# Kernel tuning notes

Measured on AMD Instinct MI355X. Metric: run time of the kernel, lower is better.

Reference implementation:

```python
import math
import jax, jax.numpy as jnp
from jax import lax
import numpy as np

D_MODEL = 1024
BATCH = 32
SEQ = 256
DEPTH = 4
DEC_BATCH = 4
DEC_SEQ = 2048
PAST_LEN = 512

GRID_W = 64
NA_HEADS = 8
NA_DH = 64
NA_ROWS = 8
NA_COLS = 16
NA_QCOL_BLOCK = 16
NA_KCOL_BLOCK = 32
DIFF_HEADS = 4
DIFF_DH = 64
RET_HEADS = 8
RET_DH = 64
RET_CHUNK = 128
LRU_WIDTH = 512
LRU_BLOCKS = 8
LRU_CONV = 4
LRU_C = 8.0
N_BRANCH = 4
BRANCH_W = 512
D_FF = 4 * D_MODEL
ROPE_BASE = 10000.0
QUERY_BLOCK = 128
EPS = 1e-6
NEG_INF = -1e30

NA_W = NA_HEADS * NA_DH
DIFF_QK_W = 2 * DIFF_HEADS * DIFF_DH
DIFF_V_W = DIFF_HEADS * 2 * DIFF_DH
RET_W = RET_HEADS * RET_DH
IN_WIDTHS = (NA_W, NA_W, NA_W, DIFF_QK_W, DIFF_QK_W, DIFF_V_W, RET_W, RET_W, RET_W, RET_W, LRU_WIDTH, LRU_WIDTH, N_BRANCH * D_MODEL)
IN_WIDTH = sum(IN_WIDTHS)


def rmsnorm(x, g):
    xf = x.astype(jnp.float32)
    y = xf * lax.rsqrt(jnp.mean(jnp.square(xf), axis=-1, keepdims=True) + EPS)
    return (y * g.astype(jnp.float32)).astype(x.dtype)


def modulation(cond, ada_w, ada_b):
    m = jax.nn.silu(cond) @ ada_w + ada_b
    return [part[:, None, :] for part in jnp.split(m, 6, axis=-1)]


def split_cols(z):
    outs = []
    start = 0
    for w in IN_WIDTHS:
        outs.append(z[..., start:start + w])
        start += w
    return outs


def split_heads(z, n_heads):
    b, t, _ = z.shape
    return z.reshape(b, t, n_heads, -1).transpose(0, 2, 1, 3)


def merge_heads(z):
    b, h, t, d = z.shape
    return z.transpose(0, 2, 1, 3).reshape(b, t, h * d)


def diff_qk_heads(z):
    b, t, _ = z.shape
    return z.reshape(b, t, 2, DIFF_HEADS, DIFF_DH).transpose(0, 2, 3, 1, 4)


def axial_angles(n, dim):
    t = jnp.arange(n)
    quarter = dim // 4
    inv = ROPE_BASE ** (-jnp.arange(quarter, dtype=jnp.float32) / quarter)
    ang_r = (t // GRID_W).astype(jnp.float32)[:, None] * inv
    ang_c = (t % GRID_W).astype(jnp.float32)[:, None] * inv
    return ang_r, ang_c


def rotate(x, ang):
    x1, x2 = jnp.split(x, 2, axis=-1)
    cos = jnp.cos(ang).astype(x.dtype)
    sin = jnp.sin(ang).astype(x.dtype)
    return jnp.concatenate([x1 * cos - x2 * sin, x2 * cos + x1 * sin], axis=-1)


def axial_rope(x, ang_r, ang_c):
    xr, xc = jnp.split(x, 2, axis=-1)
    return jnp.concatenate([rotate(xr, ang_r), rotate(xc, ang_c)], axis=-1)


def dense_attention(q, k, v):
    b, h, nq, d = q.shape
    nb = nq // QUERY_BLOCK
    scale = d ** -0.5
    qb = q.reshape(b, h, nb, QUERY_BLOCK, d).transpose(2, 0, 1, 3, 4)

    def one_block(qi):
        s = jnp.einsum('bhqd,bhkd->bhqk', qi, k).astype(jnp.float32) * scale
        p = jax.nn.softmax(s, axis=-1).astype(v.dtype)
        return jnp.einsum('bhqk,bhkd->bhqd', p, v)

    o = lax.map(one_block, qb)
    return o.transpose(1, 2, 0, 3, 4).reshape(b, h, nq, d)


def diff_attention(q, k, v, lam):
    b, _, h, nq, d = q.shape
    nb = nq // QUERY_BLOCK
    scale = d ** -0.5
    qb = q.reshape(b, 2, h, nb, QUERY_BLOCK, d).transpose(3, 0, 1, 2, 4, 5)

    def one_block(qi):
        s = jnp.einsum('bchqd,bchkd->bchqk', qi, k).astype(jnp.float32) * scale
        p = jax.nn.softmax(s, axis=-1)
        a = (p[:, 0] - lam * p[:, 1]).astype(v.dtype)
        return jnp.einsum('bhqk,bhkd->bhqd', a, v)

    o = lax.map(one_block, qb)
    return o.transpose(1, 2, 0, 3, 4).reshape(b, h, nq, v.shape[-1])


def neighbourhood_attention(q, k, v, k_ctx, v_ctx, rpb):
    b, h, n, d = q.shape
    rows = n // GRID_W
    kr = min(NA_ROWS, rows)
    ncb = GRID_W // NA_QCOL_BLOCK
    nloc = kr * NA_KCOL_BLOCK
    scale = d ** -0.5
    qcol = np.arange(GRID_W).reshape(ncb, NA_QCOL_BLOCK)
    kc0 = np.clip(np.arange(ncb) * NA_QCOL_BLOCK - NA_COLS // 2, 0, GRID_W - NA_KCOL_BLOCK)
    kcol = kc0[:, None] + np.arange(NA_KCOL_BLOCK)[None, :]
    cstart = np.clip(qcol - NA_COLS // 2, 0, GRID_W - NA_COLS)
    col_ok = jnp.asarray((kcol[:, None, :] >= cstart[:, :, None]) & (kcol[:, None, :] < cstart[:, :, None] + NA_COLS))
    dc_idx = np.clip(kcol[:, None, :] - qcol[:, :, None] + NA_COLS - 1, 0, 2 * NA_COLS - 2)
    bias_cols = rpb[:, :, dc_idx]
    kg = k.reshape(b, h, rows, GRID_W, d)
    vg = v.reshape(b, h, rows, GRID_W, d)
    qg = q.reshape(b, h, rows, ncb, NA_QCOL_BLOCK, d).transpose(2, 0, 1, 3, 4, 5)

    def one_row(args):
        r, qr = args
        rs = jnp.clip(r - kr // 2, 0, rows - kr)
        k_win = lax.dynamic_slice_in_dim(kg, rs, kr, axis=2)[:, :, :, kcol].transpose(0, 1, 3, 2, 4, 5)
        v_win = lax.dynamic_slice_in_dim(vg, rs, kr, axis=2)[:, :, :, kcol].transpose(0, 1, 3, 2, 4, 5)
        dr = rs + jnp.arange(kr) - r + NA_ROWS - 1
        bias = bias_cols[:, dr].transpose(0, 2, 3, 1, 4).astype(jnp.float32)
        s_loc = jnp.einsum('bhjqd,bhjikd->bhjqik', qr, k_win).astype(jnp.float32) * scale + bias
        s_loc = jnp.where(col_ok[:, :, None, :], s_loc, NEG_INF)
        s_ctx = jnp.einsum('bhjqd,bhpd->bhjqp', qr, k_ctx).astype(jnp.float32) * scale
        s = jnp.concatenate([s_loc.reshape(b, h, ncb, NA_QCOL_BLOCK, nloc), s_ctx], axis=-1)
        p = jax.nn.softmax(s, axis=-1).astype(v.dtype)
        o_loc = jnp.einsum('bhjqn,bhjnd->bhjqd', p[..., :nloc], v_win.reshape(b, h, ncb, nloc, d))
        o_ctx = jnp.einsum('bhjqp,bhpd->bhjqd', p[..., nloc:], v_ctx)
        return o_loc + o_ctx

    o = lax.map(one_row, (jnp.arange(rows), qg))
    return o.transpose(1, 2, 0, 3, 4, 5).reshape(b, h, n, d)


def retention_chunkwise(q, k, v, log_g, s0, include_diag):
    b, h, t, _ = q.shape
    dv = v.shape[-1]
    nc = t // RET_CHUNK
    f32 = jnp.float32
    pos = jnp.arange(RET_CHUNK, dtype=f32)
    rel = pos[:, None] - pos[None, :]
    mask = rel >= 0 if include_diag else rel > 0
    lg = log_g.astype(f32)
    dmat = jnp.where(mask, jnp.exp(jnp.where(mask, rel, 0.0) * lg[:, None, None]), 0.0)
    xi = jnp.exp((pos + 1.0) * lg[:, None])[..., None]
    zeta = jnp.exp((RET_CHUNK - 1.0 - pos) * lg[:, None])[..., None]
    g_chunk = jnp.exp(RET_CHUNK * lg)[:, None, None]

    def chunks(z):
        return z.astype(f32).reshape(b, h, nc, RET_CHUNK, -1).transpose(2, 0, 1, 3, 4)

    def step(s, qkv):
        qc, kc, vc = qkv
        inner = jnp.einsum('bhnd,bhmd->bhnm', qc, kc) * dmat
        o = jnp.einsum('bhnm,bhme->bhne', inner, vc) + jnp.einsum('bhnd,bhde->bhne', qc, s) * xi
        s = g_chunk * s + jnp.einsum('bhmd,bhme->bhde', kc * zeta, vc)
        return s, o

    s_fin, o = lax.scan(step, s0.astype(f32), (chunks(q), chunks(k), chunks(v)))
    return o.transpose(1, 2, 0, 3, 4).reshape(b, h, t, dv), s_fin


def retention_bidir(q, k, v, lg_f, lg_b, s_f0, s_b0):
    o_f, s_f = retention_chunkwise(q, k, v, lg_f, s_f0, True)
    o_b, s_b = retention_chunkwise(q[:, :, ::-1], k[:, :, ::-1], v[:, :, ::-1], lg_b, s_b0, False)
    return o_f + o_b[:, :, ::-1], s_f, s_b


def centred_dwconv(x, w, bias):
    ch = x.shape[-1]
    y = lax.conv_general_dilated(x, w[:, None, :].astype(x.dtype), window_strides=(1,),
                                 padding=[((LRU_CONV - 1) // 2, LRU_CONV // 2)],
                                 dimension_numbers=('NWC', 'WIO', 'NWC'), feature_group_count=ch)
    return y + bias


def rglru_gates(x, wa, ba, wx, bx, lam):
    b, t, w = x.shape
    xf = x.astype(jnp.float32)
    xb = xf.reshape(b, t, LRU_BLOCKS, -1)
    r = jax.nn.sigmoid(jnp.einsum('btnd,nde->btne', xb, wa.astype(jnp.float32)).reshape(b, t, w) + ba.astype(jnp.float32))
    i = jax.nn.sigmoid(jnp.einsum('btnd,nde->btne', xb, wx.astype(jnp.float32)).reshape(b, t, w) + bx.astype(jnp.float32))
    log_a = -LRU_C * r * jax.nn.softplus(-lam.astype(jnp.float32))
    a = jnp.exp(log_a)
    u = jnp.sqrt(-jnp.expm1(2.0 * log_a)) * (i * xf)
    return a, u


def linear_scan(a, u, h0):
    u = u.at[:, 0].add(a[:, 0] * h0.astype(jnp.float32))

    def combine(left, right):
        a_l, u_l = left
        a_r, u_r = right
        return a_l * a_r, a_r * u_l + u_r

    _, hs = lax.associative_scan(combine, (a, u), axis=1)
    return hs


def rglru_bidir(x, p_fwd, p_bwd, h_f0, h_b0):
    a, u = rglru_gates(x, *p_fwd)
    h_f = linear_scan(a, u, h_f0)
    a, u = rglru_gates(x[:, ::-1], *p_bwd)
    h_b = linear_scan(a, u, h_b0)
    return h_f + h_b[:, ::-1], h_f[:, -1], h_b[:, -1]


def merge_branches(ys, gate_logits, w_branch, w_out):
    y = jnp.stack(ys, axis=-2)
    proj = jnp.einsum('btkw,kwd->btkd', y, w_branch)
    g = jax.nn.sigmoid(gate_logits.reshape(gate_logits.shape[:-1] + (N_BRANCH, D_MODEL)))
    return jnp.sum(g * proj, axis=-2) @ w_out


# ... rest of the reference not shown
```

## Files before the change

### kernel.hip

```cpp
#include <hip/hip_runtime.h>
#include <hip/hip_cooperative_groups.h>
#include <cstdio>
namespace cg = cooperative_groups;

#ifndef ONE_LAUNCH
#define ONE_LAUNCH 1
#endif

typedef unsigned short bf16_t;
using bf16x8 = __attribute__((ext_vector_type(8))) short;
using bf16x4 = __attribute__((ext_vector_type(4))) short;
using f32x4 = __attribute__((ext_vector_type(4))) float;
using u32x4 = __attribute__((ext_vector_type(4))) unsigned;
#define DI __device__ __forceinline__
#define MFMA16(a, b, c) __builtin_amdgcn_mfma_f32_16x16x32_bf16((a), (b), (c), 0, 0, 0)

struct P {
  const float* in[44];
  float* out;
  char* ws;
};

constexpr int D = 1024, NCTX = 8192;
constexpr int ZLD = 4160;
// ... 119 lines not shown
#pragma unroll
      for (int mi = 0; mi < 4; ++mi)
#pragma unroll
        for (int ni = 0; ni < NI; ++ni) acc[mi][ni] = MFMA16(bfr[ni], af[mi], acc[mi][ni]);
    }
    __builtin_amdgcn_sched_barrier(0);
    if (more) {
      char* db = smem + ((kt + 1) & 1) * GEMM_BUF_BYTES;
#pragma unroll
      for (int i = 0; i < 4; ++i) *(u32x4*)(db + soff + i * 4096) = ra[i];
#pragma unroll
      for (int i = 0; i < NI; ++i) *(u32x4*)(db + 16384 + soff + i * 4096) = rb[i];
    }
    __syncthreads();
  }
}

DI void zero_acc(f32x4 (&acc)[4][4]) {
#pragma unroll
  for (int mi = 0; mi < 4; ++mi)
#pragma unroll
    for (int ni = 0; ni < 4; ++ni) acc[mi][ni] = f32x4{0.f, 0.f, 0.f, 0.f};
}
DI bool tile_sched(int iter, int tmt, int ntn, int& tm, int& tn) {
  const int G = gridDim.x, b = blockIdx.x;
  if ((G & 63) == 0 && (ntn & 7) == 0 && (tmt & 7) == 0) {
    const int groups = G >> 6, xg = b % groups, j = b / groups;
    const int srows = tmt >> 3;
    const int s = iter * groups + xg, nsuper = srows * (ntn >> 3);
    if (s >= nsuper) return false;
    tm = (s % srows) * 8 + (j & 7);
    tn = (s / srows) * 8 + (j >> 3);
    return true;
  }
  const int id = b + iter * G;
  if (id >= tmt * ntn) return false;
  tm = id % tmt;
  tn = id / tmt;
  return true;
}

constexpr int G2_STAGE = 24576;
DI void zero_acc2(f32x4 (&acc)[8][4]) {
#pragma unroll
  for (int mi = 0; mi < 8; ++mi)
#pragma unroll
    for (int ni = 0; ni < 4; ++ni) acc[mi][ni] = f32x4{0.f, 0.f, 0.f, 0.f};
}
DI void gemm2_mainloop(const bf16_t* __restrict__ A, int lda, const bf16_t* __restrict__ Bt, int ldb, int K, int row0,
                       int col0, char* smem, f32x4 (&acc)[8][4]) {
  const int tid = otid(), lane = tid & 63, wid = tid >> 6;
  const int wm = wid >> 1, wn = wid & 1, fr = lane & 15, fq = lane >> 4;
  const int c4 = tid & 3, srow = tid >> 2;
  const int soff = (srow >> 4) * 1024 + swz_off(srow & 15, c4);
  const bf16_t* Ag = A + (size_t)(row0 + srow) * lda + c4 * 8;
  const bf16_t* Bg = Bt + (size_t)(col0 + srow) * ldb + c4 * 8;
  const int aoff = wm * 8192 + swz_off(fr, fq);
  const int boff = 16384 + wn * 4096 + swz_off(fr, fq);
  u32x4 ra[4], rb[2];
#pragma unroll
  for (int i = 0; i < 4; ++i) ra[i] = *(const u32x4*)(Ag + (size_t)(i * 64) * lda);
#pragma unroll
  for (int i = 0; i < 2; ++i) rb[i] = *(const u32x4*)(Bg + (size_t)(i * 64) * ldb);
#pragma unroll
  for (int i = 0; i < 4; ++i) *(u32x4*)(smem + soff + i * 4096) = ra[i];
#pragma unroll
  for (int i = 0; i < 2; ++i) *(u32x4*)(smem + 16384 + soff + i * 4096) = rb[i];
  __syncthreads();
  const int nk = K >> 5;
  for (int kt = 0; kt < nk; ++kt) {
    const bool more = (kt + 1) < nk;
    if (more) {
      const int k1 = (kt + 1) * 32;
#pragma unroll
      for (int i = 0; i < 4; ++i) ra[i] = *(const u32x4*)(Ag + (size_t)(i * 64) * lda + k1);
#pragma unroll
      for (int i = 0; i < 2; ++i) rb[i] = *(const u32x4*)(Bg + (size_t)(i * 64) * ldb + k1);
    }
    asm volatile("" ::: "memory");
    const char* sb = smem + (kt & 1) * G2_STAGE;
    bf16x8 bfr[4];
#pragma unroll
    for (int ni = 0; ni < 4; ++ni) bfr[ni] = *(const bf16x8*)(sb + boff + ni * 1024);
#pragma unroll
    for (int mi = 0; mi < 8; ++mi) {
      bf16x8 af = *(const bf16x8*)(sb + aoff + mi * 1024);
#pragma unroll
      for (int ni = 0; ni < 4; ++ni) acc[mi][ni] = MFMA16(bfr[ni], af, acc[mi][ni]);
    }
    __builtin_amdgcn_sched_barrier(0);
    if (more) {
      char* db = smem + ((kt + 1) & 1) * G2_STAGE;
#pragma unroll
      for (int i = 0; i < 4; ++i) *(u32x4*)(db + soff + i * 4096) = ra[i];
#pragma unroll
      for (int i = 0; i < 2; ++i) *(u32x4*)(db + 16384 + soff + i * 4096) = rb[i];
    }
    __syncthreads();
  }
}

constexpr int CST_B = 272;
constexpr int CST_T = 528;
template <int MI, int NI, class F>
DI void stage_rowmajor(char* smem, f32x4 (&acc)[MI][NI], int wm, int wn, int fr, int fq, F&& tf) {
#pragma unroll
  for (int mi = 0; mi < MI; ++mi)
#pragma unroll
    for (int ni = 0; ni < NI; ++ni) {
      f32x4 v = tf(acc[mi][ni]);
      *(bf16x4*)(smem + (wm * MI * 16 + mi * 16 + fr) * CST_B + (wn * NI * 16 + ni * 16 + fq * 4) * 2) = pack4(v[0], v[1], v[2], v[3]);
      if (ni == NI - 1) __builtin_amdgcn_sched_barrier(0);
    }
}
template <int MI, int NI, class F>
DI void stage_transposed(char* smem, f32x4 (&acc)[MI][NI], int wm, int wn, int fr, int fq, F&& tf) {
#pragma unroll
  for (int mi = 0; mi < MI; ++mi)
#pragma unroll
    for (int ni = 0; ni < NI; ++ni) {
      f32x4 v = tf(acc[mi][ni]);
      char* base = smem + (wn * NI * 16 + ni * 16 + fq * 4) * CST_T + (wm * MI * 16 + mi * 16 + fr) * 2;
      *(bf16_t*)(base) = f2bf(v[0]);
      *(bf16_t*)(base + CST_T) = f2bf(v[1]);
      *(bf16_t*)(base + 2 * CST_T) = f2bf(v[2]);
      *(bf16_t*)(base + 3 * CST_T) = f2bf(v[3]);
      if (ni == NI - 1) __builtin_amdgcn_sched_barrier(0);
    }
}
template <int LINES, int CPL, int STRIDE, class D>
DI void writeout(const char* smem, int tid, D&& dst) {
#pragma unroll 4
  for (int j = 0; j < LINES * CPL / 256; ++j) {
    const int id = tid + j * 256, line = id / CPL, c = id % CPL;
    u32x4 v = *(const u32x4*)(smem + line * STRIDE + c * 16);
    *(u32x4*)dst(line, c) = v;
  }
}

DI void stage_rowmajor_rope(char* smem, f32x4 (&acc)[8][4], int wm, int wn, int fr, int fq, int rtok) {
  float inv[4];
#pragma unroll
  for (int i = 0; i < 4; ++i) inv[i] = exp2f(-(float)(fq * 4 + i) * 0.8304820237218406f);
#pragma unroll
  for (int mi = 0; mi < 8; ++mi) {
    const int t = (rtok + mi * 16 - NCTX) & 2047;
    const float gr = (float)(t >> 6), gc = (float)(t & 63);
    f32x4 o0, o1, o2, o3;
#pragma unroll
    for (int i = 0; i < 4; ++i) {
      const float sr = __sinf(gr * inv[i]), cr = __cosf(gr * inv[i]);
      const float sc = __sinf(gc * inv[i]), cc = __cosf(gc * inv[i]);
      const float a0 = acc[mi][0][i], a1 = acc[mi][1][i], a2 = acc[mi][2][i], a3 = acc[mi][3][i];
      o0[i] = a0 * cr - a1 * sr;
      o1[i] = a1 * cr + a0 * sr;
      o2[i] = a2 * cc - a3 * sc;
      o3[i] = a3 * cc + a2 * sc;
    }
    char* base = smem + (wm * 128 + mi * 16 + fr) * CST_B + (wn * 64 + fq * 4) * 2;
    *(bf16x4*)(base) = pack4(o0[0], o0[1], o0[2], o0[3]);
    *(bf16x4*)(base + 32) = pack4(o1[0], o1[1], o1[2], o1[3]);
    *(bf16x4*)(base + 64) = pack4(o2[0], o2[1], o2[2], o2[3]);
    *(bf16x4*)(base + 96) = pack4(o3[0], o3[1], o3[2], o3[3]);
    __builtin_amdgcn_sched_barrier(0);
  }
}

DI void epi_in(const P& p, int l, int row0, int col0, f32x4 (&acc)[8][4], char* smem) {
  const int tid_ = otid(), lane = tid_ & 63, wid = tid_ >> 6, wm = wid >> 1, wn = wid & 1, fr = lane & 15, fq = lane >> 4;
  const int seg = col0 >> 9;
  const bool ctx = row0 < NCTX;
  if (seg >= 12) {
    bf16_t* GF = (bf16_t*)(p.ws + WS_GF);
    const int k = (seg - 12) >> 1, tn = ((col0 - 6144) & 1023) >> 7, tm = row0 >> 8;
    bf16_t* dst = GF + (((size_t)k * 64 + tm) * 8 + tn) * 32768 + tid_ * 4;
#pragma unroll
    for (int mi = 0; mi < 8; ++mi)
#pragma unroll
      for (int ni = 0; ni < 4; ++ni)
// ... 9 lines not shown
    for (int mi = 0; mi < 8; ++mi) {
      const int r = rtok + mi * 16, b = r >> 8, t = r & 255;
      size_t off;
      if (seg == 1 || seg == 2) {
        const int h = cseg0 >> 6;
        off = (seg == 1 ? O_NAK : O_NAV) + (((size_t)(b * 4 + l) * 8 + h) * 256 + t) * 64;
      } else if (seg == 4) {
        const int comp = cseg0 >> 8, h = (cseg0 >> 6) & 3;
        off = O_DFK + ((((size_t)(b * 4 + l) * 2 + comp) * 4 + h) * 256 + t) * 64;
      } else {
        const int h = cseg0 >> 7;
        off = O_DFV + (((size_t)(b * 4 + l) * 4 + h) * 256 + t) * 128 + (cseg0 & 127);
      }
#pragma unroll
      for (int ni = 0; ni < 4; ++ni) *(f32x4*)(out + off + ni * 16 + fq * 4) = acc[mi][ni];
      __builtin_amdgcn_sched_barrier(0);
    }
  }
  auto tf_none = [](const f32x4& a) -> f32x4 { return a; };
  auto tf_scale = [](const f32x4& a) -> f32x4 { return f32x4{a[0] * 0.125f, a[1] * 0.125f, a[2] * 0.125f, a[3] * 0.125f}; };
  auto tf_silu = [](const f32x4& a) -> f32x4 { return f32x4{a[0] * sigmoidf_(a[0]), a[1] * sigmoidf_(a[1]), a[2] * sigmoidf_(a[2]), a[3] * sigmoidf_(a[3])}; };
  auto tf_gelu = [](const f32x4& a) -> f32x4 { return f32x4{gelu_tanh(a[0]), gelu_tanh(a[1]), gelu_tanh(a[2]), gelu_tanh(a[3])}; };
  const bool rowmajor = !(seg == 2 || seg == 5 || seg == 8 || seg == 11);
  if (rowmajor) {
    int zc;
    switch (seg) {
      case 0: zc = ZC_NAQ; break;
      case 1: zc = ZC_NAK; break;
      case 3: zc = ZC_DFQ; break;
      case 4: zc = ZC_DFK; break;
      case 6: zc = ZC_RTQ; break;
      case 7: zc = ZC_RTK; break;
      case 9: zc = ZC_RTG; break;
      default: zc = ZC_LRX; break;
    }
    if (!ctx && (seg == 3 || seg == 4)) stage_rowmajor_rope(smem, acc, wm, wn, fr, fq, rtok);
    else if (seg == 7) stage_rowmajor<8, 4>(smem, acc, wm, wn, fr, fq, tf_scale);
    else if (seg == 9) stage_rowmajor<8, 4>(smem, acc, wm, wn, fr, fq, tf_silu);
    else stage_rowmajor<8, 4>(smem, acc, wm, wn, fr, fq, tf_none);
    __syncthreads();
    bf16_t* zb = (bf16_t*)(p.ws + WS_Z) + (size_t)row0 * ZLD + zc + ctile;
    writeout<256, 16, CST_B>(smem, tid_, [&](int line, int c) { return zb + (size_t)line * ZLD + c * 8; });
    __syncthreads();
  }
  if (!rowmajor || (seg == 7 && ctx)) {
    if (seg == 7) stage_transposed<8, 4>(smem, acc, wm, wn, fr, fq, tf_scale);
    else if (seg == 11) stage_transposed<8, 4>(smem, acc, wm, wn, fr, fq, tf_gelu);
    else stage_transposed<8, 4>(smem, acc, wm, wn, fr, fq, tf_none);
    __syncthreads();
    if (seg == 11) {
      bf16_t* lg = (bf16_t*)(p.ws + WS_LG) + ((size_t)(row0 >> 6) * 512 + ctile) * 64;
      writeout<128, 32, CST_T>(smem, tid_, [&](int line, int c) { return lg + ((size_t)(c >> 3) * 512 + line) * 64 + (c & 7) * 8; });
    } else {
      bf16_t* tb = (bf16_t*)(p.ws + (seg == 2 ? WS_VTNA : seg == 5 ? WS_VTDF : seg == 8 ? WS_VTRT : WS_KTRT));
      int T;
      if (ctx) { T = 256; tb += ((size_t)((row0 >> 8) * 512 + ctile)) * 256 + (row0 & 255); }
      else { const int rr = row0 - NCTX; T = 2048; tb += (size_t)VT_LAT + ((size_t)((rr >> 11) * 512 + ctile)) * 2048 + (rr & 2047); }
      writeout<128, 32, CST_T>(smem, tid_, [&](int line, int c) { return tb + (size_t)line * T + c * 8; });
    }
    __syncthreads();
  }
}

DI void phase_gin(const P& p, int l, char* smem) {
  const bf16_t* A = (const bf16_t*)(p.ws + WS_H);
  const bf16_t* Bt = (const bf16_t*)(p.ws + WS_WIN);
  for (int it = 0;; ++it) {
    int tm, tn;
    if (!tile_sched(it, 64, 80, tm, tn)) break;
    f32x4 acc[8][4];
    zero_acc2(acc);
    gemm2_mainloop(A, 1024, Bt, 1024, 1024, tm * 256, tn * 128, smem, acc);
    epi_in(p, l, tm * 256, tn * 128, acc, smem);
  }
}

DI void phase_merge(const P& p, char* smem) {
  const bf16_t* Y4 = (const bf16_t*)(p.ws + WS_Y4);
  const bf16_t* WB = (const bf16_t*)(p.ws + WS_WBR);
  const bf16_t* GF = (const bf16_t*)(p.ws + WS_GF);
  bf16_t* G = (bf16_t*)(p.ws + WS_H);
  const int tid_ = otid(), lane = tid_ & 63, wid = tid_ >> 6, wm = wid >> 1, wn = wid & 1, fr = lane & 15, fq = lane >> 4;
  for (int it = 0;; ++it) {
    int tm, t64;
    if (!tile_sched(it, 128, 16, tm, t64)) break;
    const int row0 = tm * 128, col0 = t64 * 64;
    f32x4 o[4][2];
#pragma unroll
    for (int mi = 0; mi < 4; ++mi) { o[mi][0] = f32x4{0.f, 0.f, 0.f, 0.f}; o[mi][1] = f32x4{0.f, 0.f, 0.f, 0.f}; }
#pragma unroll 1
    for (int k = 0; k < 4; ++k) {
      const bf16_t* gsrc = GF + (((size_t)k * 64 + (tm >> 1)) * 8 + (t64 >> 1)) * 32768 + (((tm & 1) * 2 + (t64 & 1)) * 64 + lane) * 4 +
                           ((wm * 4) * 4 + wn * 2) * 1024;
      bf16x4 gq[4][2];
#pragma unroll
      for (int mi = 0; mi < 4; ++mi) { gq[mi][0] = *(const bf16x4*)(gsrc + (mi * 4) * 1024); gq[mi][1] = *(const bf16x4*)(gsrc + (mi * 4 + 1) * 1024); }
      f32x4 acc[4][2];
#pragma unroll
      for (int mi = 0; mi < 4; ++mi) { acc[mi][0] = f32x4{0.f, 0.f, 0.f, 0.f}; acc[mi][1] = f32x4{0.f, 0.f, 0.f, 0.f}; }
      gemm_mainloop<2>(Y4 + k * 512, 2048, WB + k * 512, 2048, 512, row0, col0, smem, acc);
#pragma unroll
      for (int mi = 0; mi < 4; ++mi)
#pragma unroll
        for (int nj = 0; nj < 2; ++nj)
#pragma unroll
          for (int i = 0; i < 4; ++i) o[mi][nj][i] += bfs2f(gq[mi][nj][i]) * acc[mi][nj][i];
    }
    stage_rowmajor<4, 2>(smem, o, wm, wn, fr, fq, [](const f32x4& a) { return a; });
    __syncthreads();
    bf16_t* gb = G + (size_t)row0 * 1024 + col0;
    writeout<128, 8, CST_B>(smem, tid_, [&](int line, int c) { return gb + (size_t)line * 1024 + c * 8; });
    __syncthreads();
  }
}

template <int MODE>
DI void phase_gemm_plain(const bf16_t* A, int K, const bf16_t* Bt, int N, bf16_t* outp, char* smem) {
  const int tid_ = otid(), lane = tid_ & 63, wid = tid_ >> 6, wm = wid >> 1, wn = wid & 1, fr = lane & 15, fq = lane >> 4;
  const int ntn = N / 128;
  for (int it = 0;; ++it) {
    int tm, tn;
    if (!tile_sched(it, 64, ntn, tm, tn)) break;
    const int row0 = tm * 256, col0 = tn * 128;
    f32x4 acc[8][4];
    zero_acc2(acc);
    gemm2_mainloop(A, K, Bt, K, K, row0, col0, smem, acc);
    stage_rowmajor<8, 4>(smem, acc, wm, wn, fr, fq, [](const f32x4& a) {
      f32x4 v = a;
      if (MODE == 1) {
        v[0] = fmaxf(v[0], 0.f); v[1] = fmaxf(v[1], 0.f); v[2] = fmaxf(v[2], 0.f); v[3] = fmaxf(v[3], 0.f);
        v[0] *= v[0]; v[1] *= v[1]; v[2] *= v[2]; v[3] *= v[3];
      }
      return v;
    });
    __syncthreads();
    bf16_t* ob = outp + (size_t)row0 * N + col0;
    writeout<256, 16, CST_B>(smem, tid_, [&](int line, int c) { return ob + (size_t)line * N + c * 8; });
    __syncthreads();
  }
}

DI void phase_mod(const P& p, char* smem) {
  float* ssil = (float*)smem;
  float* red = ssil + 5 * 1024;
  const int tid = otid();
  float* MOD = (float*)(p.ws + WS_MOD);
  for (int idx = tid; idx < 5120; idx += 256) {
    int j = idx >> 10, k = idx & 1023;
    float cv = (j == 0) ? p.in[11][k] : p.in[10][(j - 1) * 1024 + k];
    ssil[idx] = cv / (1.f + expf(-cv));
  }
  __syncthreads();
  const int cl = tid & 63, kg = tid >> 6;
  for (int item = blockIdx.x; item < 384; item += gridDim.x) {
    int l = item / 96, cgp = item % 96;
    int col = cgp * 64 + cl;
    const float* W = p.in[12] + (size_t)l * 1024 * 6144 + col;
    float a0 = 0, a1 = 0, a2 = 0, a3 = 0, a4 = 0;
    for (int k = kg * 256; k < kg * 256 + 256; ++k) {
      float w = W[(size_t)k * 6144];
      a0 += ssil[k] * w;
      a1 += ssil[1024 + k] * w;
      a2 += ssil[2048 + k] * w;
      a3 += ssil[3072 + k] * w;
      a4 += ssil[4096 + k] * w;
    }
    red[(kg * 5 + 0) * 64 + cl] = a0;
    red[(kg * 5 + 1) * 64 + cl] = a1;
    red[(kg * 5 + 2) * 64 + cl] = a2;
    red[(kg * 5 + 3) * 64 + cl] = a3;
    red[(kg * 5 + 4) * 64 + cl] = a4;
    __syncthreads();
    if (kg == 0) {
      float bias = p.in[13][l * 6144 + col];
#pragma unroll
      for (int j = 0; j < 5; ++j) {
        float s = red[(0 * 5 + j) * 64 + cl] + red[(1 * 5 + j) * 64 + cl] + red[(2 * 5 + j) * 64 + cl] + red[(3 * 5 + j) * 64 + cl];
        MOD[(size_t)(l * 5 + j) * 6144 + col] = s + bias;
      }
    }
    __syncthreads();
  }
}

DI void transpose_tile(const float* __restrict__ src, int lds_, bf16_t* __restrict__ dst, int ldd, float* tile) {
  const int tid = otid();
#pragma unroll 4
  for (int i = 0; i < 16; ++i) {
    int idx = tid + i * 256, r = idx >> 6, c = idx & 63;
    tile[r * 65 + c] = src[(size_t)r * lds_ + c];
  }
  __syncthreads();
#pragma unroll 4
  for (int i = 0; i < 16; ++i) {
// ... 86 lines not shown
  bf16_t* H = (bf16_t*)(p.ws + WS_H);
  const bf16_t* Y = (const bf16_t*)(p.ws + WS_Y);
  const bool from_inputs = (mode == 0 || (mode == 1 && l == 0));
  auto xsrc = [&](int r) -> const float* {
    return from_inputs ? ((r < NCTX) ? (p.in[0] + (size_t)r * D) : (p.in[1] + (size_t)(r - NCTX) * D)) : (X + (size_t)r * D);
  };
  int rb = blockIdx.x;
  if (rb >= 4096) return;
  float4 xn[4];
  bf16x4 yn[4];
  {
    const int r = rb * 4 + wid;
    const float* xs = xsrc(r);
#pragma unroll
    for (int j = 0; j < 4; ++j) xn[j] = *(const float4*)(xs + j * 256 + lane * 4);
    if (mode != 0) {
#pragma unroll
      for (int j = 0; j < 4; ++j) yn[j] = *(const bf16x4*)(Y + (size_t)r * D + j * 256 + lane * 4);
    }
  }
  for (; rb < 4096; rb += gridDim.x) {
    const int r = rb * 4 + wid;
    const int mi = r < NCTX ? 0 : 1 + ((r - NCTX) >> 11);
    float4 xv[4], yv[4];
#pragma unroll
    for (int j = 0; j < 4; ++j) { xv[j] = xn[j]; yv[j] = make_float4(bfs2f(yn[j][0]), bfs2f(yn[j][1]), bfs2f(yn[j][2]), bfs2f(yn[j][3])); }
    {
      const int rbn = (rb + (int)gridDim.x < 4096) ? rb + (int)gridDim.x : rb;
      const int rn = rbn * 4 + wid;
      const float* xs = xsrc(rn);
#pragma unroll
      for (int j = 0; j < 4; ++j) xn[j] = *(const float4*)(xs + j * 256 + lane * 4);
      if (mode != 0) {
#pragma unroll
        for (int j = 0; j < 4; ++j) yn[j] = *(const bf16x4*)(Y + (size_t)rn * D + j * 256 + lane * 4);
      }
    }
    if (mode != 0) {
      float ss = 0.f;
#pragma unroll
      for (int j = 0; j < 4; ++j) ss += yv[j].x * yv[j].x + yv[j].y * yv[j].y + yv[j].z * yv[j].z + yv[j].w * yv[j].w;
      ss = wave_sum(ss);
      const float rs = rsqrtf(ss * (1.f / 1024.f) + 1e-6f);
      const float* gpost = (mode == 1 ? p.in[15] : p.in[17]) + l * D;
      const float* gate = MOD + (size_t)(l * 5 + mi) * 6144 + (mode == 1 ? 2048 : 5120);
#pragma unroll
      for (int j = 0; j < 4; ++j) {
        float4 g = *(const float4*)(gpost + j * 256 + lane * 4);
        float4 gt = *(const float4*)(gate + j * 256 + lane * 4);
        xv[j].x += gt.x * (yv[j].x * rs * g.x);
        xv[j].y += gt.y * (yv[j].y * rs * g.y);
        xv[j].z += gt.z * (yv[j].z * rs * g.z);
        xv[j].w += gt.w * (yv[j].w * rs * g.w);
        *(float4*)(X + (size_t)r * D + j * 256 + lane * 4) = xv[j];
      }
    }
    int ln, off_sh, off_sc;
    const float* gpre;
    if (mode == 0) { ln = 0; gpre = p.in[14]; off_sh = 0; off_sc = 1024; }
    else if (mode == 1) { ln = l; gpre = p.in[16] + l * D; off_sh = 3072; off_sc = 4096; }
    else { ln = l + 1; gpre = p.in[14] + (l + 1) * D; off_sh = 0; off_sc = 1024; }
    if (ln < 4) {
      float ss = 0.f;
#pragma unroll
      for (int j = 0; j < 4; ++j) ss += xv[j].x * xv[j].x + xv[j].y * xv[j].y + xv[j].z * xv[j].z + xv[j].w * xv[j].w;
      ss = wave_sum(ss);
      const float rs = rsqrtf(ss * (1.f / 1024.f) + 1e-6f);
      const float* mrow = MOD + (size_t)(ln * 5 + mi) * 6144;
#pragma unroll
      for (int j = 0; j < 4; ++j) {
        int c = j * 256 + lane * 4;
        float4 g = *(const float4*)(gpre + c);
        float4 sc = *(const float4*)(mrow + off_sc + c);
        float4 sh = *(const float4*)(mrow + off_sh + c);
        *(bf16x4*)(H + (size_t)r * D + c) = pack4(xv[j].x * rs * g.x * (1.f + sc.x) + sh.x, xv[j].y * rs * g.y * (1.f + sc.y) + sh.y,
                                                  xv[j].z * rs * g.z * (1.f + sc.z) + sh.z, xv[j].w * rs * g.w * (1.f + sc.w) + sh.w);
      }
    }
  }
}

constexpr int ATT_BUF = 192 * LDT;
DI void qk_scores(const bf16x8 (&qf)[2], const bf16_t* sK, f32x4 (&S)[4], int fr, int fq) {
#pragma unroll
  for (int s = 0; s < 4; ++s) {
    f32x4 z = {0.f, 0.f, 0.f, 0.f};
#pragma unroll
    for (int ks = 0; ks < 2; ++ks) {
      bf16x8 a = *(const bf16x8*)(sK + (16 * s + fr) * LDT + ks * 32 + fq * 8);
      z = MFMA16(a, qf[ks], z);
    }
    S[s] = z;
  }
}
template <int DV>
DI void pv_step(const bf16x8 (&pb)[2], const bf16_t* sV, f32x4 (&O)[DV / 16], int fr, int fq) {
#pragma unroll
  for (int dt = 0; dt < DV / 16; ++dt) {
#pragma unroll
    for (int s2 = 0; s2 < 2; ++s2) {
      const bf16_t* base = sV + (dt * 16 + fr) * LDT + 32 * s2 + 4 * fq;
      bf16x4 lo = *(const bf16x4*)base;
      bf16x4 hi = *(const bf16x4*)(base + 16);
      bf16x8 a = __builtin_shufflevector(lo, hi, 0, 1, 2, 3, 4, 5, 6, 7);
      O[dt] = MFMA16(a, pb[s2], O[dt]);
    }
  }
}
template <int DV>
DI void softmax_pv(f32x4 (&S)[4], const bf16_t* sV, f32x4 (&O)[DV / 16], float& m, float& lsum, int fr, int fq) {
  float tm = -1e30f;
#pragma unroll
  for (int s = 0; s < 4; ++s)
#pragma unroll
    for (int i = 0; i < 4; ++i) tm = fmaxf(tm, S[s][i]);
  tm = fmaxf(tm, __shfl_xor(tm, 16));
  tm = fmaxf(tm, __shfl_xor(tm, 32));
  const float mn = fmaxf(m, tm);
  const float alpha = __expf(m - mn);
  m = mn;
  float ps = 0.f;
#pragma unroll
  for (int s = 0; s < 4; ++s)
#pragma unroll
    for (int i = 0; i < 4; ++i) {
      float pv = __expf(S[s][i] - mn);
      S[s][i] = pv;
      ps += pv;
    }
  lsum = lsum * alpha + ps;
#pragma unroll
  for (int dt = 0; dt < DV / 16; ++dt) {
    O[dt][0] *= alpha; O[dt][1] *= alpha; O[dt][2] *= alpha; O[dt][3] *= alpha;
  }
  bf16x8 pb[2];
  pb[0] = pack8(S[0], S[1]);
  pb[1] = pack8(S[2], S[3]);
  pv_step<DV>(pb, sV, O, fr, fq);
}
template <int DV, bool SOFTMAX, class TileFn, class ScoreFn>
DI void attn_loop(int ntiles, TileFn&& tile, ScoreFn&& score, const bf16x8 (&qf)[2], f32x4 (&O)[DV / 16], float& m, float& lsum,
                  bf16_t* smem, int tid) {
  const int lane = tid & 63, fr = lane & 15, fq = lane >> 4;
  u32x4 rkA[2], rvA[DV / 32], rkB[2], rvB[DV / 32];
  const int sr = tid >> 3, sc = (tid & 7) * 8;
  auto gload = [&](int j, u32x4 (&rk)[2], u32x4 (&rv)[DV / 32]) {
    const bf16_t* Kg; const bf16_t* Vg; int ldk, ldv;
    tile(j, Kg, ldk, Vg, ldv);
#pragma unroll
    for (int i = 0; i < 2; ++i) rk[i] = *(const u32x4*)(Kg + (size_t)(sr + i * 32) * ldk + sc);
#pragma unroll
    for (int i = 0; i < DV / 32; ++i) rv[i] = *(const u32x4*)(Vg + (size_t)(sr + i * 32) * ldv + sc);
  };
  auto sstore = [&](int buf, const u32x4 (&rk)[2], const u32x4 (&rv)[DV / 32]) {
    bf16_t* sK = smem + buf * ATT_BUF;
    bf16_t* sV = sK + 64 * LDT;
#pragma unroll
    for (int i = 0; i < 2; ++i) *(u32x4*)(sK + (sr + i * 32) * LDT + sc) = rk[i];
#pragma unroll
    for (int i = 0; i < DV / 32; ++i) *(u32x4*)(sV + (sr + i * 32) * LDT + sc) = rv[i];
  };
  auto compute = [&](int buf, int j) {
    const bf16_t* sK = smem + buf * ATT_BUF;
    const bf16_t* sV = sK + 64 * LDT;
    f32x4 S[4];
    qk_scores(qf, sK, S, fr, fq);
    score(j, S);
    if (SOFTMAX) {
      softmax_pv<DV>(S, sV, O, m, lsum, fr, fq);
    } else {
      bf16x8 pb[2];
      pb[0] = pack8(S[0], S[1]);
      pb[1] = pack8(S[2], S[3]);
      pv_step<DV>(pb, sV, O, fr, fq);
    }
  };
  const int last = ntiles - 1;
  gload(0, rkA, rvA);
  gload(last < 1 ? last : 1, rkB, rvB);
  sstore(0, rkA, rvA);
  __syncthreads();
  for (int j = 0; j < ntiles; j += 2) {
    gload(j + 2 < last ? j + 2 : last, rkA, rvA);
    asm volatile("" ::: "memory");
    compute(0, j);
    __builtin_amdgcn_sched_barrier(0);
    sstore(1, rkB, rvB);
    __syncthreads();
    if (j + 1 >= ntiles) break;
    gload(j + 3 < last ? j + 3 : last, rkB, rvB);
// ... 97 lines not shown
  const int T = latent ? 2048 : 256;
  const int rowbase = latent ? NCTX + b * 2048 : b * 256;
  const bf16_t* VT = (const bf16_t*)(p.ws + WS_VTDF) + (latent ? (size_t)VT_LAT + (size_t)(b * 512 + h * 128) * 2048 : (size_t)(b * 512 + h * 128) * 256);
  const bf16_t* CVT = (const bf16_t*)(p.ws + WS_CVDF) + (size_t)(b * 4 + h) * 65536;
  bf16_t* Y4 = (bf16_t*)(p.ws + WS_Y4);
  const int qrow = rowbase + qb * 64 + wid * 16 + fr;
  float d1 = p.in[20][l * 64 + lane] * p.in[21][l * 64 + lane];
  float d2 = p.in[22][l * 64 + lane] * p.in[23][l * 64 + lane];
  d1 = wave_sum(d1);
  d2 = wave_sum(d2);
  const float lam_init = 0.8f - 0.6f * expf(-0.3f * (float)l);
  const float lam = expf(d1) - expf(d2) + lam_init;
  const int nown = T >> 6;
  const int ntiles = nown + (latent ? 8 : 0);

  f32x4 O1[8];
  f32x4 O[8];
#pragma unroll 1
  for (int comp = 0; comp < 2; ++comp) {
    bf16x8 qf[2];
#pragma unroll
    for (int ks = 0; ks < 2; ++ks) qf[ks] = *(const bf16x8*)(Z + (size_t)qrow * ZLD + ZC_DFQ + comp * 256 + h * 64 + ks * 32 + fq * 8);
#pragma unroll
    for (int dt = 0; dt < 8; ++dt) O[dt] = f32x4{0.f, 0.f, 0.f, 0.f};
    float m = -1e30f, lsum = 0.f;
    const bf16_t* Kb = Z + (size_t)rowbase * ZLD + ZC_DFK + comp * 256 + h * 64;
    const bf16_t* CK = (const bf16_t*)(p.ws + WS_CKDF) + (size_t)((b * 2 + comp) * 4 + h) * 32768;
    attn_loop<128, true>(ntiles,
        [&](int j, const bf16_t*& Kg, int& ldk, const bf16_t*& Vg, int& ldv) {
          if (j < nown) { Kg = Kb + (size_t)j * 64 * ZLD; ldk = ZLD; Vg = VT + j * 64; ldv = T; }
          else { Kg = CK + (size_t)(j - nown) * 64 * 64; ldk = 64; Vg = CVT + (j - nown) * 64; ldv = 512; }
        },
        [&](int, f32x4 (&S)[4]) { scale_scores(S); }, qf, O, m, lsum, (bf16_t*)smem, tid);
    float lt = lsum + __shfl_xor(lsum, 16);
    lt += __shfl_xor(lt, 32);
    const float inv = 1.f / lt;
    if (comp == 0) {
#pragma unroll
      for (int dt = 0; dt < 8; ++dt) { O1[dt][0] = O[dt][0] * inv; O1[dt][1] = O[dt][1] * inv; O1[dt][2] = O[dt][2] * inv; O1[dt][3] = O[dt][3] * inv; }
    } else {
#pragma unroll
      for (int dt = 0; dt < 8; ++dt) {
        O[dt][0] = O1[dt][0] - lam * (O[dt][0] * inv);
        O[dt][1] = O1[dt][1] - lam * (O[dt][1] * inv);
        O[dt][2] = O1[dt][2] - lam * (O[dt][2] * inv);
        O[dt][3] = O1[dt][3] - lam * (O[dt][3] * inv);
      }
    }
  }
  float ss = 0.f;
#pragma unroll
  for (int dt = 0; dt < 8; ++dt) ss += O[dt][0] * O[dt][0] + O[dt][1] * O[dt][1] + O[dt][2] * O[dt][2] + O[dt][3] * O[dt][3];
  ss += __shfl_xor(ss, 16);
  ss += __shfl_xor(ss, 32);
  const float rsn = rsqrtf(ss * (1.f / 128.f) + 1e-6f) * (1.f - lam_init);
  const float* gn = p.in[24] + l * 128;
#pragma unroll
  for (int dt = 0; dt < 8; ++dt) {
    int dv = dt * 16 + fq * 4;
    float4 g = *(const float4*)(gn + dv);
    *(bf16x4*)(Y4 + (size_t)qrow * 2048 + 512 + h * 128 + dv) = pack4(O[dt][0] * rsn * g.x, O[dt][1] * rsn * g.y, O[dt][2] * rsn * g.z, O[dt][3] * rsn * g.w);
  }
}

DI void ret_item(const P& p, int l, bool latent, int b, int h, int qb, char* smem) {
  bf16_t* sV0 = (bf16_t*)smem + 64 * LDT;
  const int tid = otid(), lane = tid & 63, wid = tid >> 6, fr = lane & 15, fq = lane >> 4;
  const bf16_t* Z = (const bf16_t*)(p.ws + WS_Z);
  const int T = latent ? 2048 : 256;
  const int rowbase = latent ? NCTX + b * 2048 : b * 256;
  const bf16_t* VT = (const bf16_t*)(p.ws + WS_VTRT) + (latent ? (size_t)VT_LAT + (size_t)(b * 512 + h * 64) * 2048 : (size_t)(b * 512 + h * 64) * 256);
  bf16_t* Y4 = (bf16_t*)(p.ws + WS_Y4);
  const int tq = qb * 64 + wid * 16 + fr;
  const int qrow = rowbase + tq;
  const float lgf = log1pf(-expf(p.in[25][l * 8 + h]));
  const float lgb = log1pf(-expf(p.in[26][l * 8 + h]));
  bf16x8 qf[2];
#pragma unroll
  for (int ks = 0; ks < 2; ++ks) qf[ks] = *(const bf16x8*)(Z + (size_t)qrow * ZLD + ZC_RTQ + h * 64 + ks * 32 + fq * 8);
  f32x4 O[4];
#pragma unroll
  for (int dt = 0; dt < 4; ++dt) O[dt] = f32x4{0.f, 0.f, 0.f, 0.f};
  float mdummy = 0.f, ldummy = 0.f;
  const bf16_t* Kb = Z + (size_t)rowbase * ZLD + ZC_RTK + h * 64;
  attn_loop<64, false>(T >> 6,
      [&](int j, const bf16_t*& Kg, int& ldk, const bf16_t*& Vg, int& ldv) { Kg = Kb + (size_t)j * 64 * ZLD; ldk = ZLD; Vg = VT + j * 64; ldv = T; },
      [&](int j, f32x4 (&S)[4]) {
#pragma unroll
        for (int s = 0; s < 4; ++s)
#pragma unroll
          for (int i = 0; i < 4; ++i) {
            int tk = j * 64 + s * 16 + fq * 4 + i;
            int dd = tq - tk;
            float w = dd >= 0 ? __expf(lgf * (float)dd) : __expf(lgb * (float)(-dd));
            S[s][i] *= w;
          }
      },
      qf, O, mdummy, ldummy, (bf16_t*)smem, tid);
  if (latent) {
    for (int dir = 0; dir < 2; ++dir) {
      const float* S0 = (dir == 0 ? p.in[6] : p.in[7]) + ((size_t)((b * 4 + l) * 8 + h)) * 4096;
#pragma unroll
      for (int i = 0; i < 4; ++i) {
        int e = (tid + i * 256) * 4;
        float4 v = *(const float4*)(S0 + e);
        int dk = e >> 6, dv = e & 63;
        sV0[(dv + 0) * LDT + dk] = f2bf(v.x);
        sV0[(dv + 1) * LDT + dk] = f2bf(v.y);
        sV0[(dv + 2) * LDT + dk] = f2bf(v.z);
        sV0[(dv + 3) * LDT + dk] = f2bf(v.w);
      }
      __syncthreads();
      const float sc = dir == 0 ? __expf(lgf * (float)(tq + 1)) : __expf(lgb * (float)(T - tq));
      bf16x8 pb[2];
#pragma unroll
      for (int s2 = 0; s2 < 2; ++s2) {
        const bf16_t* qp = Z + (size_t)qrow * ZLD + ZC_RTQ + h * 64 + 32 * s2 + 4 * fq;
        bf16x4 lo = *(const bf16x4*)qp;
        bf16x4 hi = *(const bf16x4*)(qp + 16);
        f32x4 flo = {bfs2f(lo[0]) * sc, bfs2f(lo[1]) * sc, bfs2f(lo[2]) * sc, bfs2f(lo[3]) * sc};
        f32x4 fhi = {bfs2f(hi[0]) * sc, bfs2f(hi[1]) * sc, bfs2f(hi[2]) * sc, bfs2f(hi[3]) * sc};
        pb[s2] = pack8(flo, fhi);
      }
      pv_step<64>(pb, sV0, O, fr, fq);
      __syncthreads();
    }
  }
  float ss = 0.f;
#pragma unroll
  for (int dt = 0; dt < 4; ++dt) ss += O[dt][0] * O[dt][0] + O[dt][1] * O[dt][1] + O[dt][2] * O[dt][2] + O[dt][3] * O[dt][3];
  ss += __shfl_xor(ss, 16);
  ss += __shfl_xor(ss, 32);
  const float rsn = rsqrtf(ss * (1.f / 64.f) + 1e-6f);
  const float* gn = p.in[27] + l * 512 + h * 64;
#pragma unroll
  for (int dt = 0; dt < 4; ++dt) {
    int dv = dt * 16 + fq * 4;
    float4 g = *(const float4*)(gn + dv);
    bf16x4 sg = *(const bf16x4*)(Z + (size_t)qrow * ZLD + ZC_RTG + h * 64 + dv);
    *(bf16x4*)(Y4 + (size_t)qrow * 2048 + 1024 + h * 64 + dv) =
        pack4(O[dt][0] * rsn * g.x * bfs2f(sg[0]), O[dt][1] * rsn * g.y * bfs2f(sg[1]), O[dt][2] * rsn * g.z * bfs2f(sg[2]), O[dt][3] * rsn * g.w * bfs2f(sg[3]));
  }
}

DI void ret_state_item(const P& p, int l, int b, int h) {
  const int tid_ = otid(), lane = tid_ & 63, wid = tid_ >> 6, fr = lane & 15, fq = lane >> 4;
  const bf16_t* KT = (const bf16_t*)(p.ws + WS_KTRT) + (size_t)(b * 512 + h * 64) * 256;
  const bf16_t* VT = (const bf16_t*)(p.ws + WS_VTRT) + (size_t)(b * 512 + h * 64) * 256;
  const float lgf = log1pf(-expf(p.in[25][l * 8 + h]));
  const float lgb = log1pf(-expf(p.in[26][l * 8 + h]));
  f32x4 af[4], ab[4];
#pragma unroll
  for (int nt = 0; nt < 4; ++nt) { af[nt] = f32x4{0.f, 0.f, 0.f, 0.f}; ab[nt] = f32x4{0.f, 0.f, 0.f, 0.f}; }
  for (int ks = 0; ks < 8; ++ks) {
    const int t0 = ks * 32 + fq * 8;
    bf16x8 kraw = *(const bf16x8*)(KT + (size_t)(wid * 16 + fr) * 256 + t0);
    bf16x8 kf, kb;
#pragma unroll
    for (int j = 0; j < 8; ++j) {
      float kv = bfs2f(kraw[j]);
      int t = t0 + j;
      kf[j] = (short)f2bf(kv * __expf(lgf * (float)(255 - t)));
      kb[j] = (short)f2bf(kv * __expf(lgb * (float)t));
    }
#pragma unroll
    for (int nt = 0; nt < 4; ++nt) {
      bf16x8 vb = *(const bf16x8*)(VT + (size_t)(nt * 16 + fr) * 256 + t0);
      af[nt] = MFMA16(kf, vb, af[nt]);
      ab[nt] = MFMA16(kb, vb, ab[nt]);
    }
  }
  float* of = p.out + O_RF + ((size_t)((b * 4 + l) * 8 + h)) * 4096;
  float* ob = p.out + O_RB + ((size_t)((b * 4 + l) * 8 + h)) * 4096;
#pragma unroll
  for (int nt = 0; nt < 4; ++nt)
#pragma unroll
    for (int i = 0; i < 4; ++i) {
      int dk = wid * 16 + fq * 4 + i, dv = nt * 16 + fr;
      of[dk * 64 + dv] = af[nt][i];
// ... 394 lines not shown
```

Baseline: 7.573 ms.

## Widen merge GEMM tiles, add MFMA priority hints, factor retention decay exponentials

Adds s_setprio around MFMA blocks in the main GEMM loop and the attention QK/PV helpers, so waves issuing matrix ops get scheduling priority. Rewrites the branch-merge phase to use 128x128 tiles through a new gemm3_mainloop, halving the tile count and reusing A loads across more columns. Also replaces the per-element exp in the retention decay mask with separable precomputed factors for off-diagonal blocks, keeping the exact per-element path only on the diagonal block. Risks include higher register pressure from the larger accumulators and float underflow or overflow in the factored exponentials when distances are large.

```diff
diff --git a/kernel.hip b/kernel.hip
--- a/kernel.hip
+++ b/kernel.hip
@@ -225,12 +225,14 @@
     bf16x8 bfr[4];
 #pragma unroll
     for (int ni = 0; ni < 4; ++ni) bfr[ni] = *(const bf16x8*)(sb + boff + ni * 1024);
+    __builtin_amdgcn_s_setprio(1);
 #pragma unroll
     for (int mi = 0; mi < 8; ++mi) {
       bf16x8 af = *(const bf16x8*)(sb + aoff + mi * 1024);
 #pragma unroll
       for (int ni = 0; ni < 4; ++ni) acc[mi][ni] = MFMA16(bfr[ni], af, acc[mi][ni]);
     }
+    __builtin_amdgcn_s_setprio(0);
     __builtin_amdgcn_sched_barrier(0);
     if (more) {
       char* db = smem + ((kt + 1) & 1) * G2_STAGE;
@@ -238,6 +240,54 @@
       for (int i = 0; i < 4; ++i) *(u32x4*)(db + soff + i * 4096) = ra[i];
 #pragma unroll
       for (int i = 0; i < 2; ++i) *(u32x4*)(db + 16384 + soff + i * 4096) = rb[i];
+    }
+    __syncthreads();
+  }
+}
+
+constexpr int G3_STAGE = 16384;
+DI void gemm3_mainloop(const bf16_t* __restrict__ A, int lda, const bf16_t* __restrict__ Bt, int ldb, int K, int row0,
+                       int col0, char* smem, f32x4 (&acc)[4][4]) {
+  const int tid = otid(), lane = tid & 63, wid = tid >> 6;
+  const int wm = wid >> 1, wn = wid & 1, fr = lane & 15, fq = lane >> 4;
+  const int c4 = tid & 3, srow = tid >> 2;
+  const int soff = (srow >> 4) * 1024 + swz_off(srow & 15, c4);
+  const bf16_t* Ag = A + (size_t)(row0 + srow) * lda + c4 * 8;
+  const bf16_t* Bg = Bt + (size_t)(col0 + srow) * ldb + c4 * 8;
+  const int aoff = wm * 4096 + swz_off(fr, fq);
+  const int boff = 8192 + wn * 4096 + swz_off(fr, fq);
+  u32x4 ra[2], rb[2];
+#pragma unroll
+  for (int i = 0; i < 2; ++i) { ra[i] = *(const u32x4*)(Ag + (size_t)(i * 64) * lda); rb[i] = *(const u32x4*)(Bg + (size_t)(i * 64) * ldb); }
+#pragma unroll
+  for (int i = 0; i < 2; ++i) { *(u32x4*)(smem + soff + i * 4096) = ra[i]; *(u32x4*)(smem + 8192 + soff + i * 4096) = rb[i]; }
+  __syncthreads();
+  const int nk = K >> 5;
+  for (int kt = 0; kt < nk; ++kt) {
+    const bool more = (kt + 1) < nk;
+    if (more) {
+      const int k1 = (kt + 1) * 32;
+#pragma unroll
+      for (int i = 0; i < 2; ++i) { ra[i] = *(const u32x4*)(Ag + (size_t)(i * 64) * lda + k1); rb[i] = *(const u32x4*)(Bg + (size_t)(i * 64) * ldb + k1); }
+    }
+    asm volatile("" ::: "memory");
+    const char* sb = smem + (kt & 1) * G3_STAGE;
+    bf16x8 bfr[4];
+#pragma unroll
+    for (int ni = 0; ni < 4; ++ni) bfr[ni] = *(const bf16x8*)(sb + boff + ni * 1024);
+    __builtin_amdgcn_s_setprio(1);
+#pragma unroll
+    for (int mi = 0; mi < 4; ++mi) {
+      bf16x8 af = *(const bf16x8*)(sb + aoff + mi * 1024);
+#pragma unroll
+      for (int ni = 0; ni < 4; ++ni) acc[mi][ni] = MFMA16(bfr[ni], af, acc[mi][ni]);
+    }
+    __builtin_amdgcn_s_setprio(0);
+    __builtin_amdgcn_sched_barrier(0);
+    if (more) {
+      char* db = smem + ((kt + 1) & 1) * G3_STAGE;
+#pragma unroll
+      for (int i = 0; i < 2; ++i) { *(u32x4*)(db + soff + i * 4096) = ra[i]; *(u32x4*)(db + 8192 + soff + i * 4096) = rb[i]; }
     }
     __syncthreads();
   }
@@ -413,34 +463,32 @@
   bf16_t* G = (bf16_t*)(p.ws + WS_H);
   const int tid_ = otid(), lane = tid_ & 63, wid = tid_ >> 6, wm = wid >> 1, wn = wid & 1, fr = lane & 15, fq = lane >> 4;
   for (int it = 0;; ++it) {
-    int tm, t64;
-    if (!tile_sched(it, 128, 16, tm, t64)) break;
-    const int row0 = tm * 128, col0 = t64 * 64;
-    f32x4 o[4][2];
-#pragma unroll
-    for (int mi = 0; mi < 4; ++mi) { o[mi][0] = f32x4{0.f, 0.f, 0.f, 0.f}; o[mi][1] = f32x4{0.f, 0.f, 0.f, 0.f}; }
+    int tm, tn;
+    if (!tile_sched(it, 128, 8, tm, tn)) break;
+    const int row0 = tm * 128, col0 = tn * 128;
+    f32x4 o[4][4];
+    zero_acc(o);
 #pragma unroll 1
     for (int k = 0; k < 4; ++k) {
-      const bf16_t* gsrc = GF + (((size_t)k * 64 + (tm >> 1)) * 8 + (t64 >> 1)) * 32768 + (((tm & 1) * 2 + (t64 & 1)) * 64 + lane) * 4 +
-                           ((wm * 4) * 4 + wn * 2) * 1024;
-      bf16x4 gq[4][2];
-#pragma unroll
-      for (int mi = 0; mi < 4; ++mi) { gq[mi][0] = *(const bf16x4*)(gsrc + (mi * 4) * 1024); gq[mi][1] = *(const bf16x4*)(gsrc + (mi * 4 + 1) * 1024); }
-      f32x4 acc[4][2];
-#pragma unroll
-      for (int mi = 0; mi < 4; ++mi) { acc[mi][0] = f32x4{0.f, 0.f, 0.f, 0.f}; acc[mi][1] = f32x4{0.f, 0.f, 0.f, 0.f}; }
-      gemm_mainloop<2>(Y4 + k * 512, 2048, WB + k * 512, 2048, 512, row0, col0, smem, acc);
-#pragma unroll
-      for (int mi = 0; mi < 4; ++mi)
-#pragma unroll
-        for (int nj = 0; nj < 2; ++nj)
-#pragma unroll
-          for (int i = 0; i < 4; ++i) o[mi][nj][i] += bfs2f(gq[mi][nj][i]) * acc[mi][nj][i];
-    }
-    stage_rowmajor<4, 2>(smem, o, wm, wn, fr, fq, [](const f32x4& a) { return a; });
+      f32x4 acc[4][4];
+      zero_acc(acc);
+      gemm3_mainloop(Y4 + k * 512, 2048, WB + k * 512, 2048, 512, row0, col0, smem, acc);
+      const bf16_t* gsrc = GF + (((size_t)k * 64 + (tm >> 1)) * 8 + tn) * 32768 + (((tm & 1) * 2 + wn) * 64 + lane) * 4 + (wm * 16) * 1024;
+#pragma unroll
+      for (int mi = 0; mi < 4; ++mi) {
+        bf16x4 gq[4];
+#pragma unroll
+        for (int ni = 0; ni < 4; ++ni) gq[ni] = *(const bf16x4*)(gsrc + (mi * 4 + ni) * 1024);
+#pragma unroll
+        for (int ni = 0; ni < 4; ++ni)
+#pragma unroll
+          for (int i = 0; i < 4; ++i) o[mi][ni][i] += bfs2f(gq[ni][i]) * acc[mi][ni][i];
+      }
+    }
+    stage_rowmajor<4, 4>(smem, o, wm, wn, fr, fq, [](const f32x4& a) { return a; });
     __syncthreads();
     bf16_t* gb = G + (size_t)row0 * 1024 + col0;
-    writeout<128, 8, CST_B>(smem, tid_, [&](int line, int c) { return gb + (size_t)line * 1024 + c * 8; });
+    writeout<128, 16, CST_B>(smem, tid_, [&](int line, int c) { return gb + (size_t)line * 1024 + c * 8; });
     __syncthreads();
   }
 }
@@ -693,6 +741,7 @@
 
 constexpr int ATT_BUF = 192 * LDT;
 DI void qk_scores(const bf16x8 (&qf)[2], const bf16_t* sK, f32x4 (&S)[4], int fr, int fq) {
+  __builtin_amdgcn_s_setprio(1);
 #pragma unroll
   for (int s = 0; s < 4; ++s) {
     f32x4 z = {0.f, 0.f, 0.f, 0.f};
@@ -703,9 +752,11 @@
     }
     S[s] = z;
   }
+  __builtin_amdgcn_s_setprio(0);
 }
 template <int DV>
 DI void pv_step(const bf16x8 (&pb)[2], const bf16_t* sV, f32x4 (&O)[DV / 16], int fr, int fq) {
+  __builtin_amdgcn_s_setprio(1);
 #pragma unroll
   for (int dt = 0; dt < DV / 16; ++dt) {
 #pragma unroll
@@ -717,6 +768,7 @@
       O[dt] = MFMA16(a, pb[s2], O[dt]);
     }
   }
+  __builtin_amdgcn_s_setprio(0);
 }
 template <int DV>
 DI void softmax_pv(f32x4 (&S)[4], const bf16_t* sV, f32x4 (&O)[DV / 16], float& m, float& lsum, int fr, int fq) {
@@ -980,19 +1032,44 @@
 #pragma unroll
   for (int dt = 0; dt < 4; ++dt) O[dt] = f32x4{0.f, 0.f, 0.f, 0.f};
   float mdummy = 0.f, ldummy = 0.f;
+  const int dq = wid * 16 + fr;
+  float AF[4], BF[4], AB[4], BB[4];
+#pragma unroll
+  for (int u = 0; u < 4; ++u) {
+    AF[u] = __expf(-lgf * (float)(u * 16));
+    AB[u] = __expf(lgb * (float)(u * 16));
+    BF[u] = __expf(-lgf * (float)(fq * 4 + u));
+    BB[u] = __expf(lgb * (float)(fq * 4 + u));
+  }
   const bf16_t* Kb = Z + (size_t)rowbase * ZLD + ZC_RTK + h * 64;
   attn_loop<64, false>(T >> 6,
       [&](int j, const bf16_t*& Kg, int& ldk, const bf16_t*& Vg, int& ldv) { Kg = Kb + (size_t)j * 64 * ZLD; ldk = ZLD; Vg = VT + j * 64; ldv = T; },
       [&](int j, f32x4 (&S)[4]) {
-#pragma unroll
-        for (int s = 0; s < 4; ++s)
-#pragma unroll
-          for (int i = 0; i < 4; ++i) {
-            int tk = j * 64 + s * 16 + fq * 4 + i;
-            int dd = tq - tk;
-            float w = dd >= 0 ? __expf(lgf * (float)dd) : __expf(lgb * (float)(-dd));
-            S[s][i] *= w;
+        if (j == qb) {
+#pragma unroll
+          for (int s = 0; s < 4; ++s)
+#pragma unroll
+            for (int i = 0; i < 4; ++i) {
+              int tk = j * 64 + s * 16 + fq * 4 + i;
+              int dd = tq - tk;
+              float w = dd >= 0 ? __expf(lgf * (float)dd) : __expf(lgb * (float)(-dd));
+              S[s][i] *= w;
+            }
+        } else if (j < qb) {
+          const float qfac = __expf(lgf * (float)((qb - j) * 64 + dq));
+#pragma unroll
+          for (int s = 0; s < 4; ++s) {
+            const float f = qfac * AF[s];
+            S[s][0] *= f * BF[0]; S[s][1] *= f * BF[1]; S[s][2] *= f * BF[2]; S[s][3] *= f * BF[3];
           }
+        } else {
+          const float qfac = __expf(lgb * (float)((j - qb) * 64 - dq));
+#pragma unroll
+          for (int s = 0; s < 4; ++s) {
+            const float f = qfac * AB[s];
+            S[s][0] *= f * BB[0]; S[s][1] *= f * BB[1]; S[s][2] *= f * BB[2]; S[s][3] *= f * BB[3];
+          }
+        }
       },
       qf, O, mdummy, ldummy, (bf16_t*)smem, tid);
   if (latent) {
```

Measured after the change: 7.330 ms. 3.2% less time.
